# Performance work log

Measured on AMD Instinct MI355X. Metric: run time of the kernel, lower is better.

Reference implementation:

```python
import math
import jax
import jax.numpy as jnp
from jax import lax
import numpy as np

D_MODEL = 1024
BATCH = 16
SEQ = 256
DEPTH = 4
DEC_BATCH = 2
DEC_SEQ = 4096
PAST_LEN = 256

GRID_W = 64
MIX_W = D_MODEL
GROUP_W = MIX_W // 4
H_A = 4
DV_A = GROUP_W // H_A
DQK_A = DV_A // 2
H_B = 4
DK_B = GROUP_W // H_B
DV_B = GROUP_W // H_B
H_C = 4
NOPE_C = 64
ROPE_C = 32
V_C = GROUP_W // H_C
Q_RANK = 256
KV_RANK = 128
H_D = 4
P_D = GROUP_W // H_D
N_D = 128
G_D = 2
CONV_W = 3
CHUNK = 64
Q_BLOCK = 128
D_FF = 4 * D_MODEL
ROPE_BASE = 10000.0
EPS = 1e-6
ALPHA = (2 * DEPTH) ** 0.25
BETA_INIT = (8 * DEPTH) ** -0.25
SPLIT_SIZES = (
    H_A * 2 * DQK_A, H_A * 2 * DQK_A, H_A * DV_A,
    H_B * (2 * DK_B + DV_B), 2 * H_B, 2 * H_B, H_B * DV_B,
    Q_RANK, KV_RANK, ROPE_C,
    H_D * P_D, H_D * P_D + 2 * G_D * N_D, 2 * H_D,
)
IN_COLS = sum(SPLIT_SIZES)


def rms_norm(x, g):
    xf = x.astype(jnp.float32)
    y = xf * lax.rsqrt(jnp.mean(xf * xf, axis=-1, keepdims=True) + EPS)
    return y * g.astype(jnp.float32)


def layer_norm(x, g, b):
    xf = x.astype(jnp.float32)
    mu = jnp.mean(xf, axis=-1, keepdims=True)
    var = jnp.mean(jnp.square(xf - mu), axis=-1, keepdims=True)
    y = (xf - mu) * lax.rsqrt(var + EPS) * g.astype(jnp.float32) + b.astype(jnp.float32)
    return y.astype(x.dtype)


def l2_normalize(x):
    xf = x.astype(jnp.float32)
    return xf * lax.rsqrt(jnp.sum(xf * xf, axis=-1, keepdims=True) + EPS)


def depthwise_conv(x, w, b=None):
    pad = CONV_W // 2
    y = lax.conv_general_dilated(x, w[:, None, :].astype(x.dtype), window_strides=(1,),
                                 padding=[(pad, pad)], dimension_numbers=('NWC', 'WIO', 'NWC'),
                                 feature_group_count=x.shape[-1])
    return y if b is None else y + b.astype(x.dtype)


def rope2d_tables(length, dim):
    rows = length // GRID_W
    row_pos = jnp.repeat(jnp.arange(rows, dtype=jnp.float32), GRID_W)
    col_pos = jnp.tile(jnp.arange(GRID_W, dtype=jnp.float32), rows)
    half = dim // 2
    inv_freq = ROPE_BASE ** (-jnp.arange(0, half, 2, dtype=jnp.float32) / half)
    ang_r = row_pos[:, None] * inv_freq
    ang_c = col_pos[:, None] * inv_freq
    ang = jnp.concatenate([ang_r, ang_r, ang_c, ang_c], axis=-1)
    return jnp.cos(ang), jnp.sin(ang)


def apply_rope2d(x, cos, sin):
    qd = x.shape[-1] // 4
    x1, x2, x3, x4 = (x[..., i * qd:(i + 1) * qd] for i in range(4))
    rot = jnp.concatenate([-x2, x1, -x4, x3], axis=-1)
    shape = (1, x.shape[1]) + (1,) * (x.ndim - 3) + (x.shape[-1],)
    return x * cos.reshape(shape).astype(x.dtype) + rot * sin.reshape(shape).astype(x.dtype)


def over_query_blocks(fn, q):
    b, lq = q.shape[:2]
    nb = lq // Q_BLOCK
    blocks = jnp.moveaxis(q.reshape(b, nb, Q_BLOCK, *q.shape[2:]), 1, 0)
    out = jnp.moveaxis(lax.map(fn, blocks), 0, 1)
    return out.reshape(b, lq, *out.shape[3:])


def diff_attention(q, k, v, lam):
    scale = DQK_A ** -0.5

    def block(qb):
        s = jnp.einsum('bqhtd,bkhtd->bhtqk', qb, k).astype(jnp.float32) * scale
        p = jax.nn.softmax(s, axis=-1)
        w = p[:, :, 0] - lam * p[:, :, 1]
        return jnp.einsum('bhqk,bkhv->bqhv', w.astype(v.dtype), v)

    return over_query_blocks(block, q)


def softmax_attention(q, k, v):
    scale = q.shape[-1] ** -0.5

    def block(qb):
        s = jnp.einsum('bqhd,bkhd->bhqk', qb, k).astype(jnp.float32) * scale
        p = jax.nn.softmax(s, axis=-1)
        return jnp.einsum('bhqk,bkhv->bqhv', p.astype(v.dtype), v)

    return over_query_blocks(block, q)


def to_chunks(t):
    b, l, h = t.shape[:3]
    t = t.reshape(b, l // CHUNK, CHUNK, h, *t.shape[3:])
    return jnp.moveaxis(t, 3, 2)


def from_chunks(t):
    t = jnp.moveaxis(t, 2, 3)
    return t.reshape(t.shape[0], t.shape[1] * t.shape[2], t.shape[3], t.shape[4])


def gated_delta_chunked(q, k, v, beta, g, s0):
    qc, kc, vc, bc = to_chunks(q), to_chunks(k), to_chunks(v), to_chunks(beta)
    gc = jnp.cumsum(to_chunks(g), axis=-1)
    idx = jnp.arange(CHUNK)
    causal = idx[:, None] >= idx[None, :]
    strict = idx[:, None] > idx[None, :]
    decay = jnp.exp(jnp.where(causal, gc[..., :, None] - gc[..., None, :], -jnp.inf))
    kb = kc * bc[..., None]
    a_mat = jnp.where(strict, jnp.einsum('bchid,bchjd->bchij', kb, kc) * decay, 0.0)
    eye = jnp.eye(CHUNK, dtype=jnp.float32)
    t_mat = lax.linalg.triangular_solve(eye + a_mat, jnp.broadcast_to(eye, a_mat.shape),
                                        left_side=True, lower=True, unit_diagonal=True)
    u = t_mat @ (vc * bc[..., None])
    w = t_mat @ (kb * jnp.exp(gc)[..., None])
    qk = jnp.where(causal, jnp.einsum('bchid,bchjd->bchij', qc, kc) * decay, 0.0)
    q_dec = qc * jnp.exp(gc)[..., None]
    k_dec = kc * jnp.exp(gc[..., -1:] - gc)[..., None]
    g_last = gc[..., -1]

    def step(s, inp):
        q_i, k_i, u_i, w_i, qk_i, gl_i = inp
        v_new = u_i - w_i @ s
        o = q_i @ s + qk_i @ v_new
        s = s * jnp.exp(gl_i)[..., None, None] + jnp.einsum('bhck,bhcv->bhkv', k_i, v_new)
        return s, o

    xs = tuple(jnp.moveaxis(t, 1, 0) for t in (q_dec, k_dec, u, w, qk, g_last))
    s_fin, o = lax.scan(step, s0, xs)
    return from_chunks(jnp.moveaxis(o, 0, 1)), s_fin


def ssd_chunked(x, dt, a, bm, cm, s0):
    rep = x.shape[2] // bm.shape[2]
    bc = to_chunks(jnp.repeat(bm, rep, axis=2))
    cc = to_chunks(jnp.repeat(cm, rep, axis=2))
    xdt = to_chunks(x * dt[..., None])
    ac = jnp.cumsum(to_chunks(dt * a), axis=-1)
    idx = jnp.arange(CHUNK)
    causal = idx[:, None] >= idx[None, :]
    seg = jnp.exp(jnp.where(causal, ac[..., :, None] - ac[..., None, :], -jnp.inf))
    y_intra = jnp.einsum('bchij,bchjp->bchip', jnp.einsum('bchis,bchjs->bchij', cc, bc) * seg, xdt)
    last = ac[..., -1]
    states = jnp.einsum('bchjs,bchjp->bchps', bc * jnp.exp(last[..., None] - ac)[..., None], xdt)
    c_dec = cc * jnp.exp(ac)[..., None]

    def step(s, inp):
        c_i, st_i, last_i = inp
        y = jnp.einsum('bhis,bhps->bhip', c_i, s)
        s = s * jnp.exp(last_i)[..., None, None] + st_i
        return s, y

    xs = tuple(jnp.moveaxis(t, 1, 0) for t in (c_dec, states, last))
    s_fin, y_inter = lax.scan(step, s0, xs)
    return from_chunks(y_intra + jnp.moveaxis(y_inter, 0, 1)), s_fin


def mixer_diff(q, k, v, lam_p, norm_g, layer, rope, past_k, past_v):
    b, l = q.shape[:2]
    q = q.reshape(b, l, H_A, 2, DQK_A)
    k = k.reshape(b, l, H_A, 2, DQK_A)
    v = v.reshape(b, l, H_A, DV_A)
    own_k, own_v = k, v
    if rope is not None:
        q = apply_rope2d(q, *rope)
        k = apply_rope2d(k, *rope)
    if past_k is not None:
        k = jnp.concatenate([k, past_k.astype(k.dtype)], axis=1)
        v = jnp.concatenate([v, past_v.astype(v.dtype)], axis=1)
    lam_init = 0.8 - 0.6 * math.exp(-0.3 * layer)
    lp = lam_p.astype(jnp.float32)
    lam = jnp.exp(jnp.sum(lp[0] * lp[1])) - jnp.exp(jnp.sum(lp[2] * lp[3])) + lam_init
    o = diff_attention(q, k, v, lam)
    o = rms_norm(o, norm_g) * (1.0 - lam_init)
    return o.reshape(b, l, GROUP_W).astype(q.dtype), own_k, own_v


def mixer_deltanet(qkv, beta_raw, decay_raw, gate, conv_w, a_log, dt_bias, norm_g, past_state):
    b, l = qkv.shape[:2]
    qkv = jax.nn.silu(depthwise_conv(qkv, conv_w))
    q, k, v = jnp.split(qkv, [H_B * DK_B, 2 * H_B * DK_B], axis=-1)
    q = l2_normalize(q.reshape(b, l, H_B, DK_B)) * DK_B ** -0.5
    k = l2_normalize(k.reshape(b, l, H_B, DK_B))
    v = v.reshape(b, l, H_B, DV_B).astype(jnp.float32)
    beta = jax.nn.sigmoid(beta_raw.astype(jnp.float32)).reshape(b, l, 2, H_B)
    g = -jnp.exp(a_log.astype(jnp.float32)) * jax.nn.softplus(
        decay_raw.astype(jnp.float32).reshape(b, l, 2, H_B) + dt_bias.astype(jnp.float32))
    if past_state is None:
        s0 = jnp.zeros((b, 2, H_B, DK_B, DV_B), jnp.float32)
    else:
        s0 = past_state.astype(jnp.float32)
    fl = lambda t: jnp.flip(t, axis=1)
    o_f, s_f = gated_delta_chunked(q, k, v, beta[:, :, 0], g[:, :, 0], s0[:, 0])
    o_b, s_b = gated_delta_chunked(fl(q), fl(k), fl(v), fl(beta[:, :, 1]), fl(g[:, :, 1]), s0[:, 1])
    o = rms_norm(o_f + fl(o_b), norm_g) * jax.nn.silu(gate.reshape(b, l, H_B, DV_B).astype(jnp.float32))
    return o.reshape(b, l, GROUP_W).astype(qkv.dtype), jnp.stack([s_f, s_b], axis=1)


def mixer_mla(c_q, c_kv, k_rope, q_norm, kv_norm, w_uq, w_uk, w_uv, rope, past_ckv, past_kr):
    b, l = c_q.shape[:2]
    q = (rms_norm(c_q, q_norm).astype(c_q.dtype) @ w_uq).reshape(b, l, H_C, NOPE_C + ROPE_C)
    q_nope, q_rope = q[..., :NOPE_C], q[..., NOPE_C:]
    ckv = rms_norm(c_kv, kv_norm).astype(c_kv.dtype)
    own_ckv, own_kr = ckv, k_rope
# ... rest of the reference not shown
```

## Files before the change

### kernel.hip

```cpp
#include <hip/hip_runtime.h>
#include <hip/hip_cooperative_groups.h>
#include <cstdio>
#include <cstring>
namespace cg = cooperative_groups;

#ifndef PROBE_MASK
#define PROBE_MASK 0
#endif
#ifndef MULTI_LAUNCH
#define MULTI_LAUNCH 0
#endif

typedef unsigned short bf16;
typedef short bf16x8 __attribute__((ext_vector_type(8)));
typedef float f32x4 __attribute__((ext_vector_type(4)));
typedef unsigned u32x4 __attribute__((ext_vector_type(4)));
typedef unsigned u32x2 __attribute__((ext_vector_type(2)));

#define NTHR 256
#define NTOK 12288
#define NPROMPT 4096
#define NKROW 12800
#define DM 1024
#define NPROJ 3328
// ... 778 lines not shown
    int r = r0 + (dir ? 63 - i : i);
    long go = (long)r * 256 + gr * 128 + ch * 8;
    *(u32x4*)(sB + i * 272 + ch * 16) = *(const u32x4*)(p.sb + go);
    *(u32x4*)(sC + i * 272 + ch * 16) = *(const u32x4*)(p.sc + go);
  }
  __syncthreads();
  const float last = sAc[63];
  if (tid == 0) p.plast[item] = last;
  for (int id = tid; id < 512; id += NTHR) {
    int i = id >> 3, ch = id & 7;
    int r = r0 + (dir ? 63 - i : i);
    u32x4 v = *(const u32x4*)(p.sx + (long)r * 256 + h * 64 + ch * 8);
    float dt = sDt[i];
#pragma unroll
    for (int q = 0; q < 4; ++q) {
      *(bf16*)(sXT + (ch * 8 + 2 * q) * 144 + i * 2) = f2bf(lo2f(v[q]) * dt);
      *(bf16*)(sXT + (ch * 8 + 2 * q + 1) * 144 + i * 2) = f2bf(hi2f(v[q]) * dt);
    }
  }
  for (int id = tid; id < 1024; id += NTHR) {
    int i = id >> 4, ch = id & 15;
    u32x4 v = *(const u32x4*)(sB + i * 272 + ch * 16);
    float e = __expf(last - sAc[i]);
#pragma unroll
    for (int q = 0; q < 4; ++q) {
      *(bf16*)(sBT + (ch * 8 + 2 * q) * 144 + i * 2) = f2bf(lo2f(v[q]) * e);
      *(bf16*)(sBT + (ch * 8 + 2 * q + 1) * 144 + i * 2) = f2bf(hi2f(v[q]) * e);
    }
  }
  const long ob = (long)item * 8192;
  for (int id = tid; id < 1024; id += NTHR) {
    int i = id >> 4, c8 = id & 15;
    int blk = (c8 >> 2) * 32, gg = c8 & 3;
    float e = __expf(sAc[i]);
    u32x2 lo = *(const u32x2*)(sC + i * 272 + (blk + 4 * gg) * 2);
    u32x2 hi = *(const u32x2*)(sC + i * 272 + (blk + 16 + 4 * gg) * 2);
    u32x4 o;
    o[0] = pack2(lo2f(lo[0]) * e, hi2f(lo[0]) * e); o[1] = pack2(lo2f(lo[1]) * e, hi2f(lo[1]) * e);
    o[2] = pack2(lo2f(hi[0]) * e, hi2f(hi[0]) * e); o[3] = pack2(lo2f(hi[1]) * e, hi2f(hi[1]) * e);
    *(u32x4*)(p.pcd + ob + i * 128 + c8 * 8) = o;
  }
  __syncthreads();
  f32x4 G[4];
#pragma unroll
  for (int mt = 0; mt < 4; ++mt) G[mt] = (f32x4){0.f, 0.f, 0.f, 0.f};
#pragma unroll
  for (int ks = 0; ks < 4; ++ks) {
    bf16x8 bC = *(const bf16x8*)(sC + (16 * w + lr) * 272 + ks * 64 + g * 16);
#pragma unroll
    for (int mt = 0; mt < 4; ++mt) {
      bf16x8 aB = *(const bf16x8*)(sB + (16 * mt + lr) * 272 + ks * 64 + g * 16);
      G[mt] = mfma(aB, bC, G[mt]);
    }
  }
  {
    const int i = 16 * w + lr;
    const float ai = sAc[i];
#pragma unroll
    for (int mt = 0; mt < 4; ++mt)
#pragma unroll
      for (int j = 0; j < 4; ++j) {
        int jj = 16 * mt + 4 * g + j;
        G[mt][j] = (i >= jj) ? G[mt][j] * __expf(ai - sAc[jj]) : 0.f;
      }
  }
  bf16x8 bM[2];
  bM[0] = pack8(G[0], G[1]); bM[1] = pack8(G[2], G[3]);
  {
    float* Y = dir ? p.yb : p.yf;
    const int i = 16 * w + lr;
    const int r = r0 + (dir ? 63 - i : i);
#pragma unroll
    for (int mp = 0; mp < 4; ++mp) {
      f32x4 y = (f32x4){0.f, 0.f, 0.f, 0.f};
#pragma unroll
      for (int kb = 0; kb < 2; ++kb) {
        u32x2 lo = *(const u32x2*)(sXT + (16 * mp + lr) * 144 + (kb * 32 + 4 * g) * 2);
        u32x2 hi = *(const u32x2*)(sXT + (16 * mp + lr) * 144 + (kb * 32 + 16 + 4 * g) * 2);
        u32x4 a; a[0] = lo[0]; a[1] = lo[1]; a[2] = hi[0]; a[3] = hi[1];
        y = mfma(__builtin_bit_cast(bf16x8, a), bM[kb], y);
      }
      *(f32x4*)(Y + (long)r * 256 + h * 64 + 16 * mp + 4 * g) = y;
    }
  }
  {
    bf16x8 bX[2];
#pragma unroll
    for (int ks = 0; ks < 2; ++ks) bX[ks] = *(const bf16x8*)(sXT + (16 * w + lr) * 144 + ks * 64 + g * 16);
#pragma unroll
    for (int mt = 0; mt < 8; ++mt) {
      f32x4 s = (f32x4){0.f, 0.f, 0.f, 0.f};
#pragma unroll
      for (int ks = 0; ks < 2; ++ks) {
        bf16x8 a = *(const bf16x8*)(sBT + (16 * mt + lr) * 144 + ks * 64 + g * 16);
        s = mfma(a, bX[ks], s);
      }
      u32x2 o; o[0] = pack2(s[0], s[1]); o[1] = pack2(s[2], s[3]);
      *(u32x2*)(p.pst + ob + (16 * w + lr) * 128 + 16 * mt + 4 * g) = o;
    }
  }
  __syncthreads();
}

__device__ __forceinline__ void dn_chain(const P& p, int l, int cidx, char* smem) {
  const int tid = get_tid(), lane = tid & 63, w = tid >> 6, g = lane >> 4, lr = lane & 15;
  const int dir = cidx & 1, h = (cidx >> 1) & 3, seq = cidx >> 3;
  int row0, L, krow0, Lk; long vtb;
  seq_info(seq, row0, L, krow0, Lk, vtb);
  const int n = L >> 6, cg0 = row0 >> 6;
  const int dvc = 16 * w + lr;
  constexpr int MSZ = 64 * 144, STG = 4 * MSZ;
  f32x4 S[4];
  if (seq >= 16) {
    const float* s0 = p.in[4] + ((((long)(seq - 16) * 4 + l) * 2 + dir) * 4 + h) * 4096;
#pragma unroll
    for (int mt = 0; mt < 4; ++mt)
#pragma unroll
      for (int j = 0; j < 4; ++j) S[mt][j] = s0[(16 * mt + 4 * g + j) * 64 + dvc];
  } else {
#pragma unroll
    for (int mt = 0; mt < 4; ++mt) S[mt] = (f32x4){0.f, 0.f, 0.f, 0.f};
  }
  bf16* O = dir ? p.ob : p.of;
  u32x4 rg[8]; u32x2 un[4]; float gln;
  auto item_of = [&](int c) __attribute__((always_inline)) { const int oc = dir ? n - 1 - c : c; return ((cg0 + oc) * 4 + h) * 2 + dir; };
  auto gload = [&](int item) __attribute__((always_inline)) {
    const long ob = (long)item * 4096;
#pragma unroll
    for (int i = 0; i < 8; ++i) {
      const int mat = i >> 1, rem = tid + 256 * (i & 1);
      const bf16* base = (mat == 0) ? p.pw : (mat == 1) ? p.pqd : (mat == 2) ? p.pqk : p.pkd;
      rg[i] = *(const u32x4*)(base + ob + rem * 8);
    }
#pragma unroll
    for (int mt = 0; mt < 4; ++mt) un[mt] = *(const u32x2*)(p.pu + ob + dvc * 64 + 16 * mt + 4 * g);
    gln = p.pgl[item];
  };
  auto sstore = [&](int st) __attribute__((always_inline)) {
#pragma unroll
    for (int i = 0; i < 8; ++i) {
      const int mat = i >> 1, rem = tid + 256 * (i & 1), row = rem >> 3, ch = rem & 7;
      *(u32x4*)(smem + st * STG + mat * MSZ + row * 144 + ch * 16) = rg[i];
    }
  };
  gload(item_of(0));
  sstore(0);
  __syncthreads();
  for (int c = 0; c < n; ++c) {
    const int oc = dir ? n - 1 - c : c;
    u32x2 uc[4];
#pragma unroll
    for (int mt = 0; mt < 4; ++mt) uc[mt] = un[mt];
    const float egl = __expf(gln);
    if (c + 1 < n) gload(item_of(c + 1));
    __builtin_amdgcn_sched_barrier(0);
    const char* sb = smem + (c & 1) * STG + lr * 144 + g * 16;
    bf16x8 bS[2];
    bS[0] = pack8(S[0], S[1]); bS[1] = pack8(S[2], S[3]);
    f32x4 vn[4], o[4];
#pragma unroll
    for (int mt = 0; mt < 4; ++mt) {
      f32x4 a = (f32x4){0.f, 0.f, 0.f, 0.f}, b = (f32x4){0.f, 0.f, 0.f, 0.f};
#pragma unroll
      for (int ks = 0; ks < 2; ++ks) {
        bf16x8 aw = *(const bf16x8*)(sb + 0 * MSZ + mt * 16 * 144 + ks * 64);
        bf16x8 aq = *(const bf16x8*)(sb + 1 * MSZ + mt * 16 * 144 + ks * 64);
        a = mfma(aw, bS[ks], a);
        b = mfma(aq, bS[ks], b);
      }
      vn[mt][0] = lo2f(uc[mt][0]) - a[0]; vn[mt][1] = hi2f(uc[mt][0]) - a[1];
      vn[mt][2] = lo2f(uc[mt][1]) - a[2]; vn[mt][3] = hi2f(uc[mt][1]) - a[3];
      o[mt] = b;
    }
    bf16x8 bV[2];
    bV[0] = pack8(vn[0], vn[1]); bV[1] = pack8(vn[2], vn[3]);
#pragma unroll
    for (int mt = 0; mt < 4; ++mt) {
      f32x4 sn;
#pragma unroll
      for (int j = 0; j < 4; ++j) sn[j] = S[mt][j] * egl;
#pragma unroll
      for (int kb = 0; kb < 2; ++kb) {
        bf16x8 aqk = *(const bf16x8*)(sb + 2 * MSZ + mt * 16 * 144 + kb * 64);
        bf16x8 akd = *(const bf16x8*)(sb + 3 * MSZ + mt * 16 * 144 + kb * 64);
        o[mt] = mfma(aqk, bV[kb], o[mt]);
        sn = mfma(akd, bV[kb], sn);
      }
      S[mt] = sn;
    }
#pragma unroll
    for (int mt = 0; mt < 4; ++mt)
#pragma unroll
      for (int j = 0; j < 4; ++j) {
        int i = 16 * mt + 4 * g + j;
        int r = (cg0 + oc) * 64 + (dir ? 63 - i : i);
        O[(long)r * 256 + h * 64 + dvc] = f2bf(o[mt][j]);
      }
    __builtin_amdgcn_sched_barrier(0);
    if (c + 1 < n) sstore((c + 1) & 1);
    __syncthreads();
  }
  if (seq < 16) {
    float* so = p.out + O_SD + ((((long)seq * 4 + l) * 2 + dir) * 4 + h) * 4096;
#pragma unroll
    for (int mt = 0; mt < 4; ++mt)
#pragma unroll
      for (int j = 0; j < 4; ++j) so[(16 * mt + 4 * g + j) * 64 + dvc] = S[mt][j];
  }
}

__device__ __forceinline__ void ssd_chain(const P& p, int l, int cidx, char* smem) {
  const int tid = get_tid(), lane = tid & 63, w = tid >> 6, g = lane >> 4, lr = lane & 15;
  const int dir = cidx & 1, h = (cidx >> 1) & 3, seq = cidx >> 3;
  int row0, L, krow0, Lk; long vtb;
  seq_info(seq, row0, L, krow0, Lk, vtb);
  const int n = L >> 6, cg0 = row0 >> 6;
  const int pc = 16 * w + lr;
  constexpr int STG = 64 * 272;
  f32x4 S[8];
  if (seq >= 16) {
    const float* s0 = p.in[7] + ((((long)(seq - 16) * 4 + l) * 2 + dir) * 4 + h) * 8192;
#pragma unroll
    for (int mt = 0; mt < 8; ++mt) S[mt] = *(const f32x4*)(s0 + pc * 128 + 16 * mt + 4 * g);
  } else {
#pragma unroll
    for (int mt = 0; mt < 8; ++mt) S[mt] = (f32x4){0.f, 0.f, 0.f, 0.f};
  }
  float* Y = dir ? p.yb : p.yf;
  u32x4 rg[4]; u32x2 stn[8]; float yn[16]; float lastn;
  auto item_of = [&](int c) __attribute__((always_inline)) { const int oc = dir ? n - 1 - c : c; return ((cg0 + oc) * 4 + h) * 2 + dir; };
  auto gload = [&](int c) __attribute__((always_inline)) {
    const int oc = dir ? n - 1 - c : c;
    const int item = ((cg0 + oc) * 4 + h) * 2 + dir;
    const long ob = (long)item * 8192;
#pragma unroll
    for (int i = 0; i < 4; ++i) rg[i] = *(const u32x4*)(p.pcd + ob + (tid + 256 * i) * 8);
#pragma unroll
    for (int mt = 0; mt < 8; ++mt) stn[mt] = *(const u32x2*)(p.pst + ob + pc * 128 + 16 * mt + 4 * g);
#pragma unroll
    for (int mt = 0; mt < 4; ++mt)
#pragma unroll
      for (int j = 0; j < 4; ++j) {
        int i = 16 * mt + 4 * g + j;
        int r = (cg0 + oc) * 64 + (dir ? 63 - i : i);
        yn[mt * 4 + j] = Y[(long)r * 256 + h * 64 + pc];
      }
    lastn = p.plast[item];
  };
  auto sstore = [&](int st) __attribute__((always_inline)) {
#pragma unroll
    for (int i = 0; i < 4; ++i) {
      const int id = tid + 256 * i, row = id >> 4, ch = id & 15;
      *(u32x4*)(smem + st * STG + row * 272 + ch * 16) = rg[i];
    }
  };
  gload(0);
  sstore(0);
  __syncthreads();
  for (int c = 0; c < n; ++c) {
    const int oc = dir ? n - 1 - c : c;
    u32x2 stc[8]; float yc[16];
#pragma unroll
    for (int mt = 0; mt < 8; ++mt) stc[mt] = stn[mt];
#pragma unroll
    for (int q = 0; q < 16; ++q) yc[q] = yn[q];
    const float el = __expf(lastn);
    if (c + 1 < n) gload(c + 1);
    __builtin_amdgcn_sched_barrier(0);
    const char* sb = smem + (c & 1) * STG + lr * 272 + g * 16;
    bf16x8 bS[4];
#pragma unroll
    for (int ks = 0; ks < 4; ++ks) bS[ks] = pack8(S[2 * ks], S[2 * ks + 1]);
#pragma unroll
    for (int mt = 0; mt < 4; ++mt) {
      f32x4 y = (f32x4){0.f, 0.f, 0.f, 0.f};
#pragma unroll
      for (int ks = 0; ks < 4; ++ks) {
        bf16x8 a = *(const bf16x8*)(sb + mt * 16 * 272 + ks * 64);
        y = mfma(a, bS[ks], y);
      }
#pragma unroll
      for (int j = 0; j < 4; ++j) {
        int i = 16 * mt + 4 * g + j;
        int r = (cg0 + oc) * 64 + (dir ? 63 - i : i);
        Y[(long)r * 256 + h * 64 + pc] = yc[mt * 4 + j] + y[j];
      }
    }
#pragma unroll
    for (int mt = 0; mt < 8; ++mt) {
      S[mt][0] = S[mt][0] * el + lo2f(stc[mt][0]); S[mt][1] = S[mt][1] * el + hi2f(stc[mt][0]);
      S[mt][2] = S[mt][2] * el + lo2f(stc[mt][1]); S[mt][3] = S[mt][3] * el + hi2f(stc[mt][1]);
    }
    __builtin_amdgcn_sched_barrier(0);
    if (c + 1 < n) sstore((c + 1) & 1);
    __syncthreads();
  }
  if (seq < 16) {
    float* so = p.out + O_SS + ((((long)seq * 4 + l) * 2 + dir) * 4 + h) * 8192;
#pragma unroll
    for (int mt = 0; mt < 8; ++mt) *(f32x4*)(so + pc * 128 + 16 * mt + 4 * g) = S[mt];
  }
}

template <bool MLA, int NQ>
__device__ __forceinline__ void attn_item(const P& p, int l, int seq, int h, int qb, int sub, char* smem) {
  constexpr int KS = MLA ? 3 : 1;
  constexpr int KSTR = MLA ? 208 : 80;
  constexpr int NKC = MLA ? 3 : 1;
  constexpr int KCH = MLA ? 12 : 4;
  constexpr int BUF = 64 * KSTR + 64 * 144;
  const int tid = get_tid(), lane = tid & 63, w = tid >> 6, g = lane >> 4, lr = lane & 15;
  int row0, L, krow0, Lk; long vtbase;
  seq_info(seq, row0, L, krow0, Lk, vtbase);
  const int r0 = row0 + qb * (NQ * 64) + w * (NQ * 16);
  const int nkt = Lk >> 6;
  const bf16* vt = (MLA ? p.vtm : p.vtd) + vtbase + (long)h * 64 * Lk;
  bf16x8 bq[KS][NQ];
#pragma unroll
  for (int nt = 0; nt < NQ; ++nt) {
    const int r = r0 + nt * 16 + lr;
    if (MLA) {
      const float sc = 0.10206207261596577f * LOG2E;
#pragma unroll
      for (int ks = 0; ks < KS; ++ks) {
        u32x4 v = *(const u32x4*)(p.qm + (long)r * 384 + h * 96 + ks * 32 + g * 8);
        u32x4 o;
#pragma unroll
        for (int q = 0; q < 4; ++q) o[q] = pack2(lo2f(v[q]) * sc, hi2f(v[q]) * sc);
        bq[ks][nt] = __builtin_bit_cast(bf16x8, o);
      }
    } else {
      bq[0][nt] = *(const bf16x8*)(p.qd + (long)r * 256 + h * 64 + sub * 32 + g * 8);
    }
  }
  f32x4 O[4][NQ];
  float mx[NQ], ls[NQ];
#pragma unroll
  for (int nt = 0; nt < NQ; ++nt) {
    mx[nt] = 0.f; ls[nt] = 0.f;
#pragma unroll
    for (int mv = 0; mv < 4; ++mv) O[mv][nt] = (f32x4){0.f, 0.f, 0.f, 0.f};
  }
  u32x4 kreg0[NKC], vreg0[2], kreg1[NKC], vreg1[2];
  auto load_tile = [&](int kt, u32x4 (&kreg)[NKC], u32x4 (&vreg)[2]) __attribute__((always_inline)) {
#pragma unroll
    for (int i = 0; i < NKC; ++i) {
      int id = tid + 256 * i, key = id / KCH, ch = id % KCH;
      long kr = krow0 + kt * 64 + key;
      if (MLA) {
        if (ch < 8) kreg[i] = *(const u32x4*)(p.knope + kr * 256 + h * 64 + ch * 8);
        else kreg[i] = *(const u32x4*)(p.kr + kr * 32 + (ch - 8) * 8);
      } else kreg[i] = *(const u32x4*)(p.kd + kr * 256 + h * 64 + sub * 32 + ch * 8);
    }
#pragma unroll
    for (int i = 0; i < 2; ++i) {
      int id = tid + 256 * i, v = id >> 3, ch = id & 7;
      vreg[i] = *(const u32x4*)(vt + (long)v * Lk + kt * 64 + ch * 8);
    }
  };
  auto store_tile = [&](int b, const u32x4 (&kreg)[NKC], const u32x4 (&vreg)[2]) __attribute__((always_inline)) {
    char* sK = smem + b * BUF; char* sV = sK + 64 * KSTR;
#pragma unroll
    for (int i = 0; i < NKC; ++i) {
      int id = tid + 256 * i, key = id / KCH, ch = id % KCH;
      *(u32x4*)(sK + key * KSTR + ch * 16) = kreg[i];
    }
#pragma unroll
    for (int i = 0; i < 2; ++i) {
      int id = tid + 256 * i, v = id >> 3, ch = id & 7;
      int blk = (ch >> 2) * 32, u0 = 2 * (ch & 3), u1 = u0 + 1;
      int p0 = (u0 < 4) ? 2 * u0 : 2 * (u0 - 4) + 1, p1 = (u1 < 4) ? 2 * u1 : 2 * (u1 - 4) + 1;
      u32x2 a, bb; a[0] = vreg[i][0]; a[1] = vreg[i][1]; bb[0] = vreg[i][2]; bb[1] = vreg[i][3];
      *(u32x2*)(sV + v * 144 + (blk + p0 * 4) * 2) = a;
      *(u32x2*)(sV + v * 144 + (blk + p1 * 4) * 2) = bb;
    }
  };
  auto compute = [&](int cur) __attribute__((always_inline)) {
    const char* sK = smem + cur * BUF; const char* sV = sK + 64 * KSTR;
    f32x4 s[4][NQ];
#pragma unroll
    for (int mt = 0; mt < 4; ++mt) {
#pragma unroll
      for (int nt = 0; nt < NQ; ++nt) s[mt][nt] = (f32x4){-mx[nt], -mx[nt], -mx[nt], -mx[nt]};
#pragma unroll
      for (int ks = 0; ks < KS; ++ks) {
        bf16x8 aK = *(const bf16x8*)(sK + (mt * 16 + lr) * KSTR + ks * 64 + g * 16);
#pragma unroll
        for (int nt = 0; nt < NQ; ++nt) s[mt][nt] = mfma(aK, bq[ks][nt], s[mt][nt]);
      }
    }
    float tm[NQ];
#pragma unroll
    for (int nt = 0; nt < NQ; ++nt) {
      float t0 = fmaxf(fmaxf(s[0][nt][0], s[0][nt][1]), fmaxf(s[0][nt][2], s[0][nt][3]));
#pragma unroll
      for (int mt = 1; mt < 4; ++mt) t0 = fmaxf(t0, fmaxf(fmaxf(s[mt][nt][0], s[mt][nt][1]), fmaxf(s[mt][nt][2], s[mt][nt][3])));
      t0 = fmaxf(t0, __shfl_xor(t0, 16));
      t0 = fmaxf(t0, __shfl_xor(t0, 32));
      tm[nt] = t0;
    }
    if (__any((tm[0] > 8.f) || (tm[NQ - 1] > 8.f))) {
#pragma unroll
      for (int nt = 0; nt < NQ; ++nt) {
        const float d = fmaxf(tm[nt], 0.f);
        const float al = ex2(-d);
        mx[nt] += d; ls[nt] *= al;
#pragma unroll
        for (int mv = 0; mv < 4; ++mv)
#pragma unroll
          for (int j = 0; j < 4; ++j) O[mv][nt][j] *= al;
#pragma unroll
        for (int mt = 0; mt < 4; ++mt)
#pragma unroll
          for (int j = 0; j < 4; ++j) s[mt][nt][j] -= d;
      }
    }
    bf16x8 bP[2][NQ];
#pragma unroll
    for (int nt = 0; nt < NQ; ++nt) {
      float su = 0.f;
#pragma unroll
      for (int mt = 0; mt < 4; ++mt)
#pragma unroll
        for (int j = 0; j < 4; ++j) { float e = ex2(s[mt][nt][j]); s[mt][nt][j] = e; su += e; }
      ls[nt] += su;
      bP[0][nt] = pack8(s[0][nt], s[1][nt]);
      bP[1][nt] = pack8(s[2][nt], s[3][nt]);
    }
#pragma unroll
    for (int mv = 0; mv < 4; ++mv)
#pragma unroll
      for (int kb = 0; kb < 2; ++kb) {
        bf16x8 aV = *(const bf16x8*)(sV + (mv * 16 + lr) * 144 + kb * 64 + g * 16);
#pragma unroll
        for (int nt = 0; nt < NQ; ++nt) O[mv][nt] = mfma(aV, bP[kb][nt], O[mv][nt]);
      }
  };
  load_tile(0, kreg0, vreg0);
  load_tile(1, kreg1, vreg1);
  store_tile(0, kreg0, vreg0);
  __syncthreads();
  for (int kt = 0; kt < nkt; kt += 2) {
    load_tile(min(kt + 2, nkt - 1), kreg0, vreg0);
    __builtin_amdgcn_sched_barrier(0);
    compute(0);
    __builtin_amdgcn_sched_barrier(0);
    store_tile(1, kreg1, vreg1);
    __syncthreads();
    load_tile(min(kt + 3, nkt - 1), kreg1, vreg1);
    __builtin_amdgcn_sched_barrier(0);
    compute(1);
    __builtin_amdgcn_sched_barrier(0);
    store_tile(0, kreg0, vreg0);
    __syncthreads();
  }
#pragma unroll
  for (int nt = 0; nt < NQ; ++nt) {
    const int r = r0 + nt * 16 + lr;
    float sm = ls[nt];
    sm += __shfl_xor(sm, 16); sm += __shfl_xor(sm, 32);
    const float inv = 1.f / sm;
    if (MLA) {
#pragma unroll
      for (int mv = 0; mv < 4; ++mv) {
        u32x2 o; o[0] = pack2(O[mv][nt][0] * inv, O[mv][nt][1] * inv);
        o[1] = pack2(O[mv][nt][2] * inv, O[mv][nt][3] * inv);
        *(u32x2*)(p.hbf + (long)r * LDH + 512 + h * 64 + mv * 16 + 4 * g) = o;
      }
    } else {
#pragma unroll
      for (int mv = 0; mv < 4; ++mv) {
        u32x2 o; o[0] = pack2(O[mv][nt][0] * inv, O[mv][nt][1] * inv); o[1] = pack2(O[mv][nt][2] * inv, O[mv][nt][3] * inv);
        *(u32x2*)(p.ao + ((long)sub * NTOK + r) * 256 + h * 64 + mv * 16 + 4 * g) = o;
      }
    }
  }
}

#define P4_ITEMS 1696
__device__ __forceinline__ void p4_item(const P& p, int l, int it, char* smem, int skip_ssd) {
  int kind, a0 = 0, a1 = 0, a2 = 0, a3 = 0;
  if (it < 16) { kind = 0; a0 = 128 + it; }
  else if (it < 32) { kind = 1; a0 = 128 + it - 16; }
  else if (it < 288) { int q = it - 32; kind = 3; a0 = 16 + (q >> 7); a1 = (q >> 5) & 3; a2 = q & 31; }
  else if (it < 544) { int q = it - 288; kind = 2; a3 = q & 1; q >>= 1; a0 = 16 + (q >> 7); a1 = (q >> 5) & 3; a2 = q & 31; }
  else if (it < 1056) { int u = it - 544; int q = 256 + (u >> 1); kind = 4; a3 = q & 1; q >>= 1; a0 = 16 + (q >> 7); a1 = (q >> 5) & 3; a2 = (q & 31) * 2 + (u & 1); }
  else if (it < 1184) { kind = 0; a0 = it - 1056; }
  else if (it < 1312) { kind = 1; a0 = it - 1184; }
  else if (it < 1440) { int q = it - 1312; kind = 3; a0 = q >> 3; a1 = (q >> 1) & 3; a2 = q & 1; }
  else { int q = it - 1440; kind = 2; a3 = q & 1; q >>= 1; a0 = q >> 3; a1 = (q >> 1) & 3; a2 = q & 1; }
  if (kind == 0) dn_chain(p, l, a0, smem);
  else if (kind == 1) { if (!skip_ssd) ssd_chain(p, l, a0, smem); }
  else if (kind == 2) attn_item<false, 2>(p, l, a0, a1, a2, a3, smem);
  else if (kind == 3) attn_item<true, 2>(p, l, a0, a1, a2, 0, smem);
  else attn_item<false, 1>(p, l, a0, a1, a2, a3, smem);
}

__device__ __forceinline__ void finalize_rows(const P& p, int l, int item) {
  const int tid_ = get_tid(); const int lane = tid_ & 63, w = tid_ >> 6;
  const int r = item * 4 + w;
  const bf16* pr = p.proj + (long)r * NPROJ;
  const int c = lane * 4;
  {
    const float* lp = p.in[13] + l * 128;
    float d0 = 0.f, d1 = 0.f;
    for (int i = 0; i < 32; ++i) { d0 += lp[i] * lp[32 + i]; d1 += lp[64 + i] * lp[96 + i]; }
    const float lam_init = 0.8f - 0.6f * expf(-0.3f * (float)l);
    const float lam = expf(d0) - expf(d1) + lam_init;
    const u32x2 ua = *(const u32x2*)(p.ao + (long)r * 256 + c), ub = *(const u32x2*)(p.ao + ((long)NTOK + r) * 256 + c);
    const f32x4 a = (f32x4){lo2f(ua[0]), hi2f(ua[0]), lo2f(ua[1]), hi2f(ua[1])}, b = (f32x4){lo2f(ub[0]), hi2f(ub[0]), lo2f(ub[1]), hi2f(ub[1])};
    float o[4], ss = 0.f;
#pragma unroll
    for (int j = 0; j < 4; ++j) { o[j] = a[j] - lam * b[j]; ss += o[j] * o[j]; }
    ss += __shfl_xor(ss, 1); ss += __shfl_xor(ss, 2); ss += __shfl_xor(ss, 4); ss += __shfl_xor(ss, 8);
    float rs = rsqrtf(ss * (1.f / 64.f) + EPS_F) * (1.f - lam_init);
    f32x4 gn = *(const f32x4*)(p.in[14] + l * 64 + (c & 63));
    u32x2 out;
    out[0] = pack2(o[0] * rs * gn[0], o[1] * rs * gn[1]);
    out[1] = pack2(o[2] * rs * gn[2], o[3] * rs * gn[3]);
    *(u32x2*)(p.hbf + (long)r * LDH + c) = out;
  }
  {
    const u32x2 ua = *(const u32x2*)(p.of + (long)r * 256 + c), ub = *(const u32x2*)(p.ob + (long)r * 256 + c);
    const f32x4 a = (f32x4){lo2f(ua[0]), hi2f(ua[0]), lo2f(ua[1]), hi2f(ua[1])}, b = (f32x4){lo2f(ub[0]), hi2f(ub[0]), lo2f(ub[1]), hi2f(ub[1])};
    float o[4], ss = 0.f;
#pragma unroll
    for (int j = 0; j < 4; ++j) { o[j] = a[j] + b[j]; ss += o[j] * o[j]; }
    ss += __shfl_xor(ss, 1); ss += __shfl_xor(ss, 2); ss += __shfl_xor(ss, 4); ss += __shfl_xor(ss, 8);
    float rs = rsqrtf(ss * (1.f / 64.f) + EPS_F);
    f32x4 gn = *(const f32x4*)(p.in[18] + l * 64 + (c & 63));
    u32x2 gt = *(const u32x2*)(pr + C_BGATE + c);
    float gv[4] = {lo2f(gt[0]), hi2f(gt[0]), lo2f(gt[1]), hi2f(gt[1])};
    u32x2 out;
    out[0] = pack2(o[0] * rs * gn[0] * siluf(gv[0]), o[1] * rs * gn[1] * siluf(gv[1]));
    out[1] = pack2(o[2] * rs * gn[2] * siluf(gv[2]), o[3] * rs * gn[3] * siluf(gv[3]));
    *(u32x2*)(p.hbf + (long)r * LDH + 256 + c) = out;
  }
  {
    f32x4 a = *(const f32x4*)(p.yf + (long)r * 256 + c), b = *(const f32x4*)(p.yb + (long)r * 256 + c);
    u32x2 xx = *(const u32x2*)(p.sx + (long)r * 256 + c);
    u32x2 zz = *(const u32x2*)(pr + C_DZ + c);
    float xv[4] = {lo2f(xx[0]), hi2f(xx[0]), lo2f(xx[1]), hi2f(xx[1])};
    float zv[4] = {lo2f(zz[0]), hi2f(zz[0]), lo2f(zz[1]), hi2f(zz[1])};
    float dsk = p.in[28][l * 4 + (lane >> 4)];
    float y[4], ss = 0.f;
#pragma unroll
    for (int j = 0; j < 4; ++j) { y[j] = (a[j] + b[j] + dsk * xv[j]) * siluf(zv[j]); ss += y[j] * y[j]; }
    ss += __shfl_xor(ss, 1); ss += __shfl_xor(ss, 2); ss += __shfl_xor(ss, 4); ss += __shfl_xor(ss, 8); ss += __shfl_xor(ss, 16);
    float rs = rsqrtf(ss * (1.f / 128.f) + EPS_F);
    f32x4 gn = *(const f32x4*)(p.in[29] + l * 256 + c);
    u32x2 out;
    out[0] = pack2(y[0] * rs * gn[0], y[1] * rs * gn[1]);
    out[1] = pack2(y[2] * rs * gn[2], y[3] * rs * gn[3]);
    *(u32x2*)(p.hbf + (long)r * LDH + 768 + c) = out;
  }
}

struct EpiProj {
  static constexpr bool STAGED = true;
  bf16* dst; int ld;
  __device__ __forceinline__ f32x4 transform(int r, int c, f32x4 v) const { return v; }
};
struct EpiRes {
  static constexpr bool STAGED = true;
  bf16* dst; int ld;
  const bf16* xb; const float* mod; int gate_idx; int l;
  __device__ __forceinline__ f32x4 transform(int r, int c, f32x4 v) const {
    const int modi = (r < NPROMPT) ? 0 : 1 + ((r - NPROMPT) >> 12);
    const float gt = mod[((long)l * 3 + modi) * 6144 + gate_idx * 1024 + c];
#pragma unroll
    for (int j = 0; j < 4; ++j) v[j] = ALPHA_F * bf2f(xb[(long)(r + j) * 2048 + c]) + gt * v[j];
    return v;
  }
};
struct EpiAct {
  static constexpr bool STAGED = true;
  bf16* dst; int ld;
  __device__ __forceinline__ f32x4 transform(int r, int c, f32x4 v) const {
#pragma unroll
    for (int j = 0; j < 4; ++j) { float x = fmaxf(v[j], 0.f); v[j] = x * x; }
    return v;
  }
};
struct EpiUq {
  static constexpr bool STAGED = true;
  bf16* dst; int ld;
  const P* p;
  __device__ __forceinline__ f32x4 transform(int r, int c, f32x4 v) const {
    const int cc = c % 96;
    const bool ropecol = cc >= 64;
    const int d = (cc - 64) & 31;
    const float sg = ((d >> 3) & 1) ? 1.f : -1.f;
#pragma unroll
    for (int j = 0; j < 4; ++j) {
      float x = v[j];
      float xp = __shfl_xor(x, 8);
      const int rr = r + j;
      if (ropecol && rr >= NPROMPT) {
        float cs, sn; rope_cs(*p, (rr - NPROMPT) & 4095, d, cs, sn);
        x = x * cs + sg * xp * sn;
      }
      v[j] = x;
    }
    return v;
  }
};
struct EpiUkv {
  static constexpr bool STAGED = false;
  const P* p;
  __device__ __forceinline__ void operator()(int r, int c, f32x4 v) const {
    if (c < 256) {
#pragma unroll
      for (int j = 0; j < 4; ++j) p->knope[(long)(r + j) * 256 + c] = f2bf(v[j]);
    } else {
      long base; int key, Lk;
      if (r < NPROMPT) { base = (long)(r >> 8) * 65536; key = r & 255; Lk = 256; }
      else { int rr = r - NPROMPT; int b = rr / 4352; key = rr - b * 4352; Lk = 4352; base = 1048576L + (long)b * (256L * 4352L); }
      u32x2 o; o[0] = pack2(v[0], v[1]); o[1] = pack2(v[2], v[3]);
      *(u32x2*)(p->vtm + base + (long)(c - 256) * Lk + key) = o;
    }
  }
};

__device__ __forceinline__ void xcd_local_barrier(const P& p, const Sched& sc, unsigned* cnt) {
  asm volatile("s_waitcnt vmcnt(0)" ::: "memory");
  __syncthreads();
  if (threadIdx.x == 0) {
    xb_add(cnt, 1u);
    XB_SPIN(xb_ld(cnt) < (unsigned)sc.nloc, p.bar);
  }
  __syncthreads();
}
__device__ __forceinline__ void xcd_ln_then_sync(const P& p, const Sched& sc, int mode, const float* lg, const float* lb, int l,
                                                  int shift_idx, int scale_idx, unsigned* cnt) {
  const int base = sc.xcc * 12 * 16;
  for (int t = sc.rank; t < 192; t += sc.nloc) lnmod_rows(p, base + t, mode, lg, lb, l, shift_idx, scale_idx);
  asm volatile("s_waitcnt vmcnt(0)" ::: "memory");
  __syncthreads();
  if (threadIdx.x == 0) {
    xb_add(cnt, 1u);
    XB_SPIN(xb_ld(cnt) < (unsigned)sc.nloc, p.bar);
  }
  __syncthreads();
}

#define NPHASE 42
__device__ __forceinline__ void run_phase(const P& p, int ph, char* smem, const Sched& sc, int skip_ssd = 0) {
  const int bid = blockIdx.x, nb = gridDim.x;
  if (ph == 0) {
    for (int t = bid; t < 193 + 872; t += nb) {
      if (t < 193) pre_item(p, t, smem);
      else { const int q = t - 193; wconv_item(p, 0, q < WC_IN ? q : q + (WC_OUT + WC_FF1 + WC_FF2), smem); }
    }
    return;
  }
  if (ph == 41) {
    for (int t = bid; t < NTOK / 8; t += nb) lnmod_rows(p, t, 2, p.in[33] + 3 * DM, p.in[34] + 3 * DM, 3, 0, 0);
    return;
  }
  const int l = (ph - 1) / 10, s = (ph - 1) % 10;
  switch (s) {
    case 0: {
      for (int t = bid; t < NTOK / 8; t += nb) {
        if (l == 0) lnmod_rows(p, t, 0, nullptr, nullptr, l, 0, 1);
        else lnmod_rows(p, t, 1, p.in[33] + (l - 1) * DM, p.in[34] + (l - 1) * DM, l, 0, 1);
      }
    } break;
    case 1: {
      EpiProj e{p.proj, NPROJ};
      int mt, nt;
      if (sc.ok) {
        unsigned* cnt = p.bar + XCD_BAR_WORDS + 4096 + ((l * 2 + 0) * 8 + sc.xcc) * 64;
        if (l == 0) xcd_ln_then_sync(p, sc, 0, nullptr, nullptr, l, 0, 1, cnt);
        else xcd_ln_then_sync(p, sc, 1, p.in[33] + (l - 1) * DM, p.in[34] + (l - 1) * DM, l, 0, 1, cnt);
      }
      for (int it = 0; sched_tile(sc, 96, 26, 8, it, mt, nt); ++it) gemm_tile(p.hbf, LDH, p.winT, LDH, DM, mt * 128, nt * 128, smem, e);
      {
        int k = -1;
        if (sc.ok && sc.nloc == 64) { if (sc.rank >= 56 && sc.rank < 60) k = sc.xcc * 4 + (sc.rank - 56); }
        else if (bid < 2 * NT_PAST) k = bid;
        if (k >= 0) { if (k < NT_PAST) prep_diff(p, l, NT_OWN + k); else prep_mla(p, l, NT_OWN + k - NT_PAST); }
      }
    } break;
    case 2: {
      for (int t = bid; t < 4 * NT_OWN; t += nb) {
        if (t < NT_OWN) prep_dn(p, l, t);
        else if (t < 2 * NT_OWN) prep_ssd(p, l, t - NT_OWN);
        else if (t < 3 * NT_OWN) prep_diff(p, l, t - 2 * NT_OWN);
        else prep_mla(p, l, t - 3 * NT_OWN);
      }
    } break;
    case 3: {
      EpiUq eq{p.qm, 384, &p}; EpiUkv ek{&p};
      for (int t = bid; t < 1536 + 1536 + 288 + 400; t += nb) {
        if (t < 1536) dn_chunk_prep(p, t, smem);
        else if (t < 3072) ssd_chunk_prep(p, l, t - 1536, smem);
        else if (t < 3360) { int q = t - 3072; gemm_tile(p.cqn, LDQ, p.wuqT, LDQ, 256, (q / 3) * 128, (q % 3) * 128, smem, eq); }
        else { int q = t - 3360; gemm_tile(p.ckv, LDC, p.wukvT, LDC, 128, (q / 4) * 128, (q % 4) * 128, smem, ek); }
      }
    } break;
    case 4: {
      unsigned* cnt = p.bar + XCD_BAR_WORDS + 1024 + l * 64;
      for (;;) {
        __syncthreads();
        if (threadIdx.x == 0) sc.st[3] = xb_add(cnt, 1u);
        __syncthreads();
        const int it = (int)sc.st[3];
        const int nwc = (l == 0) ? (WC_OUT + WC_FF1) : 0;
        if (it >= P4_ITEMS + nwc) break;
        if (it < P4_ITEMS) p4_item(p, l, it, smem, skip_ssd);
        else wconv_item(p, l, WC_IN + (it - P4_ITEMS), smem);
      }
    } break;
    case 5: {
      if (sc.ok) { for (int t = sc.rank; t < 384; t += sc.nloc) finalize_rows(p, l, sc.xcc * 384 + t); }
      else for (int t = bid; t < NTOK / 4; t += nb) finalize_rows(p, l, t);
    } break;
    case 6: {
      EpiRes e{(bf16*)p.out + 1024, 2048, (const bf16*)p.out, p.mod, 2, l};
      int mt, nt;
      for (int it = 0; sched_tile(sc, 96, 8, 8, it, mt, nt); ++it) gemm_tile(p.hbf, LDH, p.woutT, LDH, DM, mt * 128, nt * 128, smem, e);
      {
        unsigned* cnt = p.bar + XCD_BAR_WORDS + 1024 + 512 + l * 64;
        for (;;) {
          __syncthreads();
          if (threadIdx.x == 0) sc.st[3] = xb_add(cnt, 1u);
          __syncthreads();
          const int q = (int)sc.st[3];
          if (q >= WC_FF2) break;
          wconv_item(p, l, WC_IN + WC_OUT + WC_FF1 + q, smem);
        }
      }
    } break;
    case 7: {
      for (int t = bid; t < NTOK / 8; t += nb) lnmod_rows(p, t, 1, p.in[31] + l * DM, p.in[32] + l * DM, l, 3, 4);
    } break;
    case 8: {
      EpiAct e{p.act, LDACT};
      int mt, nt;
      if (sc.ok) {
        unsigned* cnt = p.bar + XCD_BAR_WORDS + 4096 + ((l * 2 + 1) * 8 + sc.xcc) * 64;
        xcd_ln_then_sync(p, sc, 1, p.in[31] + l * DM, p.in[32] + l * DM, l, 3, 4, cnt);
      }
      for (int it = 0; sched_tile(sc, 96, 32, 8, it, mt, nt); ++it) gemm_tile(p.hbf, LDH, p.wff1T, LDH, DM, mt * 128, nt * 128, smem, e);
    } break;
    case 9: {
      EpiRes e{(bf16*)p.out + 1024, 2048, (const bf16*)p.out, p.mod, 5, l};
      int mt, nt;
      for (int it = 0; sched_tile(sc, 96, 8, 8, it, mt, nt); ++it) gemm_tile(p.act, LDACT, p.wff2T, LDACT, DFF, mt * 128, nt * 128, smem, e);
      if (l < 3) {
        unsigned* cnt = p.bar + XCD_BAR_WORDS + 1024 + 256 + l * 64;
        for (;;) {
          __syncthreads();
          if (threadIdx.x == 0) sc.st[3] = xb_add(cnt, 1u);
          __syncthreads();
          const int q = (int)sc.st[3];
          if (q >= 872 + WC_OUT + WC_FF1) break;
          if (q < 872) wconv_item(p, l + 1, q < WC_IN ? q : q + (WC_OUT + WC_FF1 + WC_FF2), smem);
          else wconv_item(p, l + 1, WC_IN + (q - 872), smem);
        }
      }
    } break;
  }
}

__global__ void __launch_bounds__(NTHR, 2) mega(P p, int ph_lo, int ph_hi, int coop) {
  __shared__ __attribute__((aligned(16))) char smem[SMEM_BYTES];
  __shared__ uint4 xb_words;
  if (threadIdx.x == 0) xb_words = make_uint4(0u, 0u, 0u, 0u);
  __syncthreads();
  XcdBarrier xb;
  xb.bar = p.bar; xb.x = 0; xb.st = (volatile LAS unsigned*)&xb_words;
  Sched sc; sc.xcc = 0; sc.rank = 0; sc.nloc = 1; sc.ok = 0; sc.st = (volatile LAS unsigned*)&xb_words;
  if (coop) {
    xb = xcd_barrier_post(p.bar, (volatile LAS unsigned*)&xb_words);
    if (threadIdx.x == 0) xb_words.z = xb_add(&p.bar[XCD_BAR_WORDS + 64 * xb.x], 1u);
    __syncthreads();
    sc.xcc = (int)xb.x; sc.rank = (int)((volatile LAS unsigned*)&xb_words)[2];
  }
  if (ph_hi > 1000) cg::this_grid().sync();
#define GRID_SYNC() xcd_barrier(xb)
  for (int ph = ph_lo; ph < ph_hi; ++ph) {
    if (coop && ph > ph_lo) {
      const unsigned nl = ((volatile LAS unsigned*)&xb_words)[0], nxx = ((volatile LAS unsigned*)&xb_words)[1];
      if (ph == ph_lo + 1) {
        unsigned hi = 0u;
#pragma unroll
        for (int j = 8; j < 16; ++j) hi |= xb_ld(&p.bar[XB_XCNT(j)]);
        sc.ok = (nxx == 8u && hi == 0u && nl > 0u) ? 1 : 0;
      }
      sc.nloc = (int)nl;
    }
    if (sc.ok && ph >= 1 && ph <= 40 && (((ph - 1) % 10) == 0 || ((ph - 1) % 10) == 7)) continue;
    run_phase(p, ph, smem, sc);
    if (coop && ph + 1 < ph_hi) {
      const int sph = (ph >= 1 && ph <= 40) ? (ph - 1) % 10 : -1;
      if (sc.ok && (sph == 5 || sph == 6)) xcd_local_barrier(p, sc, p.bar + XCD_BAR_WORDS + 8192 + ((((ph - 1) / 10) * 2 + (sph - 5)) * 8 + sc.xcc) * 64);
      else GRID_SYNC();
// ... 98 lines not shown
```

Before: 4.291 ms.

## Drop split NQ=1 diff-attention items and raise wave priority around MFMA blocks

Removes the NQ template parameter so every differential-attention item processes two 16-row query tiles per wave. The long-sequence items that were previously split into twice as many NQ=1 items are merged, cutting the phase-4 item count and the redundant K/V tile loads. It also wraps the QK and PV MFMA loops in s_setprio(1) so MFMA-issuing waves get scheduling priority. The trade-off is fewer, coarser items, which may leave work less evenly balanced across workgroups.

```diff
diff --git a/kernel.hip b/kernel.hip
--- a/kernel.hip
+++ b/kernel.hip
@@ -1104,7 +1104,7 @@
   }
 }
 
-template <bool MLA, int NQ>
+template <bool MLA>
 __device__ __forceinline__ void attn_item(const P& p, int l, int seq, int h, int qb, int sub, char* smem) {
   constexpr int KS = MLA ? 3 : 1;
   constexpr int KSTR = MLA ? 208 : 80;
@@ -1114,12 +1114,12 @@
   const int tid = get_tid(), lane = tid & 63, w = tid >> 6, g = lane >> 4, lr = lane & 15;
   int row0, L, krow0, Lk; long vtbase;
   seq_info(seq, row0, L, krow0, Lk, vtbase);
-  const int r0 = row0 + qb * (NQ * 64) + w * (NQ * 16);
+  const int r0 = row0 + qb * 128 + w * 32;
   const int nkt = Lk >> 6;
   const bf16* vt = (MLA ? p.vtm : p.vtd) + vtbase + (long)h * 64 * Lk;
-  bf16x8 bq[KS][NQ];
-#pragma unroll
-  for (int nt = 0; nt < NQ; ++nt) {
+  bf16x8 bq[KS][2];
+#pragma unroll
+  for (int nt = 0; nt < 2; ++nt) {
     const int r = r0 + nt * 16 + lr;
     if (MLA) {
       const float sc = 0.10206207261596577f * LOG2E;
@@ -1135,10 +1135,10 @@
       bq[0][nt] = *(const bf16x8*)(p.qd + (long)r * 256 + h * 64 + sub * 32 + g * 8);
     }
   }
-  f32x4 O[4][NQ];
-  float mx[NQ], ls[NQ];
-#pragma unroll
-  for (int nt = 0; nt < NQ; ++nt) {
+  f32x4 O[4][2];
+  float mx[2], ls[2];
+#pragma unroll
+  for (int nt = 0; nt < 2; ++nt) {
     mx[nt] = 0.f; ls[nt] = 0.f;
 #pragma unroll
     for (int mv = 0; mv < 4; ++mv) O[mv][nt] = (f32x4){0.f, 0.f, 0.f, 0.f};
@@ -1179,21 +1179,22 @@
   };
   auto compute = [&](int cur) __attribute__((always_inline)) {
     const char* sK = smem + cur * BUF; const char* sV = sK + 64 * KSTR;
-    f32x4 s[4][NQ];
+    f32x4 s[4][2];
+    __builtin_amdgcn_s_setprio(1);
 #pragma unroll
     for (int mt = 0; mt < 4; ++mt) {
-#pragma unroll
-      for (int nt = 0; nt < NQ; ++nt) s[mt][nt] = (f32x4){-mx[nt], -mx[nt], -mx[nt], -mx[nt]};
+      s[mt][0] = (f32x4){-mx[0], -mx[0], -mx[0], -mx[0]}; s[mt][1] = (f32x4){-mx[1], -mx[1], -mx[1], -mx[1]};
 #pragma unroll
       for (int ks = 0; ks < KS; ++ks) {
         bf16x8 aK = *(const bf16x8*)(sK + (mt * 16 + lr) * KSTR + ks * 64 + g * 16);
-#pragma unroll
-        for (int nt = 0; nt < NQ; ++nt) s[mt][nt] = mfma(aK, bq[ks][nt], s[mt][nt]);
-      }
-    }
-    float tm[NQ];
-#pragma unroll
-    for (int nt = 0; nt < NQ; ++nt) {
+        s[mt][0] = mfma(aK, bq[ks][0], s[mt][0]);
+        s[mt][1] = mfma(aK, bq[ks][1], s[mt][1]);
+      }
+    }
+    __builtin_amdgcn_s_setprio(0);
+    float tm[2];
+#pragma unroll
+    for (int nt = 0; nt < 2; ++nt) {
       float t0 = fmaxf(fmaxf(s[0][nt][0], s[0][nt][1]), fmaxf(s[0][nt][2], s[0][nt][3]));
 #pragma unroll
       for (int mt = 1; mt < 4; ++mt) t0 = fmaxf(t0, fmaxf(fmaxf(s[mt][nt][0], s[mt][nt][1]), fmaxf(s[mt][nt][2], s[mt][nt][3])));
@@ -1201,9 +1202,9 @@
       t0 = fmaxf(t0, __shfl_xor(t0, 32));
       tm[nt] = t0;
     }
-    if (__any((tm[0] > 8.f) || (tm[NQ - 1] > 8.f))) {
-#pragma unroll
-      for (int nt = 0; nt < NQ; ++nt) {
+    if (__any((tm[0] > 8.f) || (tm[1] > 8.f))) {
+#pragma unroll
+      for (int nt = 0; nt < 2; ++nt) {
         const float d = fmaxf(tm[nt], 0.f);
         const float al = ex2(-d);
         mx[nt] += d; ls[nt] *= al;
@@ -1217,9 +1218,9 @@
           for (int j = 0; j < 4; ++j) s[mt][nt][j] -= d;
       }
     }
-    bf16x8 bP[2][NQ];
-#pragma unroll
-    for (int nt = 0; nt < NQ; ++nt) {
+    bf16x8 bP[2][2];
+#pragma unroll
+    for (int nt = 0; nt < 2; ++nt) {
       float su = 0.f;
 #pragma unroll
       for (int mt = 0; mt < 4; ++mt)
@@ -1229,14 +1230,16 @@
       bP[0][nt] = pack8(s[0][nt], s[1][nt]);
       bP[1][nt] = pack8(s[2][nt], s[3][nt]);
     }
+    __builtin_amdgcn_s_setprio(1);
 #pragma unroll
     for (int mv = 0; mv < 4; ++mv)
 #pragma unroll
       for (int kb = 0; kb < 2; ++kb) {
         bf16x8 aV = *(const bf16x8*)(sV + (mv * 16 + lr) * 144 + kb * 64 + g * 16);
-#pragma unroll
-        for (int nt = 0; nt < NQ; ++nt) O[mv][nt] = mfma(aV, bP[kb][nt], O[mv][nt]);
-      }
+        O[mv][0] = mfma(aV, bP[kb][0], O[mv][0]);
+        O[mv][1] = mfma(aV, bP[kb][1], O[mv][1]);
+      }
+    __builtin_amdgcn_s_setprio(0);
   };
   load_tile(0, kreg0, vreg0);
   load_tile(1, kreg1, vreg1);
@@ -1257,7 +1260,7 @@
     __syncthreads();
   }
 #pragma unroll
-  for (int nt = 0; nt < NQ; ++nt) {
+  for (int nt = 0; nt < 2; ++nt) {
     const int r = r0 + nt * 16 + lr;
     float sm = ls[nt];
     sm += __shfl_xor(sm, 16); sm += __shfl_xor(sm, 32);
@@ -1279,23 +1282,21 @@
   }
 }
 
-#define P4_ITEMS 1696
+#define P4_ITEMS 1440
 __device__ __forceinline__ void p4_item(const P& p, int l, int it, char* smem, int skip_ssd) {
   int kind, a0 = 0, a1 = 0, a2 = 0, a3 = 0;
   if (it < 16) { kind = 0; a0 = 128 + it; }
   else if (it < 32) { kind = 1; a0 = 128 + it - 16; }
   else if (it < 288) { int q = it - 32; kind = 3; a0 = 16 + (q >> 7); a1 = (q >> 5) & 3; a2 = q & 31; }
-  else if (it < 544) { int q = it - 288; kind = 2; a3 = q & 1; q >>= 1; a0 = 16 + (q >> 7); a1 = (q >> 5) & 3; a2 = q & 31; }
-  else if (it < 1056) { int u = it - 544; int q = 256 + (u >> 1); kind = 4; a3 = q & 1; q >>= 1; a0 = 16 + (q >> 7); a1 = (q >> 5) & 3; a2 = (q & 31) * 2 + (u & 1); }
-  else if (it < 1184) { kind = 0; a0 = it - 1056; }
-  else if (it < 1312) { kind = 1; a0 = it - 1184; }
-  else if (it < 1440) { int q = it - 1312; kind = 3; a0 = q >> 3; a1 = (q >> 1) & 3; a2 = q & 1; }
-  else { int q = it - 1440; kind = 2; a3 = q & 1; q >>= 1; a0 = q >> 3; a1 = (q >> 1) & 3; a2 = q & 1; }
+  else if (it < 800) { int q = it - 288; kind = 2; a3 = q & 1; q >>= 1; a0 = 16 + (q >> 7); a1 = (q >> 5) & 3; a2 = q & 31; }
+  else if (it < 928) { kind = 0; a0 = it - 800; }
+  else if (it < 1056) { kind = 1; a0 = it - 928; }
+  else if (it < 1184) { int q = it - 1056; kind = 3; a0 = q >> 3; a1 = (q >> 1) & 3; a2 = q & 1; }
+  else { int q = it - 1184; kind = 2; a3 = q & 1; q >>= 1; a0 = q >> 3; a1 = (q >> 1) & 3; a2 = q & 1; }
   if (kind == 0) dn_chain(p, l, a0, smem);
   else if (kind == 1) { if (!skip_ssd) ssd_chain(p, l, a0, smem); }
-  else if (kind == 2) attn_item<false, 2>(p, l, a0, a1, a2, a3, smem);
-  else if (kind == 3) attn_item<true, 2>(p, l, a0, a1, a2, 0, smem);
-  else attn_item<false, 1>(p, l, a0, a1, a2, a3, smem);
+  else if (kind == 2) attn_item<false>(p, l, a0, a1, a2, a3, smem);
+  else attn_item<true>(p, l, a0, a1, a2, 0, smem);
 }
 
 __device__ __forceinline__ void finalize_rows(const P& p, int l, int item) {
```

Result: no change. 4.217 ms (-1.7%).
